# Performance work log

Hardware: AMD Instinct MI355X
Metric: run time of the kernel (lower is better)

## Reference

```python
import jax, jax.numpy as jnp
from jax import lax
import numpy as np


D_MODEL = 1024
BATCH = 32
SEQ = 2048
DEPTH = 2

HEAD_DIM = D_MODEL // 16
MIX_WIDTH = D_MODEL // 2
FOX_HEADS = MIX_WIDTH // HEAD_DIM
SWA_Q_HEADS = MIX_WIDTH // HEAD_DIM
SWA_KV_HEADS = 2
SWA_WINDOW = 128
MLSTM_HEADS = 4
MLSTM_HEAD_DIM = MIX_WIDTH // MLSTM_HEADS
CONV_WIDTH = 4
D_FF = 4 * D_MODEL
N_BRANCHES = 3
BLOCK = 128
ROPE_THETA = 10000.0
EPS = 1e-6

IN_SPLITS = (
    MIX_WIDTH, MIX_WIDTH, MIX_WIDTH, FOX_HEADS,
    SWA_Q_HEADS * HEAD_DIM, SWA_KV_HEADS * HEAD_DIM, SWA_KV_HEADS * HEAD_DIM,
    MIX_WIDTH, MIX_WIDTH, MIX_WIDTH, MLSTM_HEADS, MLSTM_HEADS, MIX_WIDTH,
    N_BRANCHES * D_MODEL,
)
IN_WIDTH = sum(IN_SPLITS)


def _rmsnorm(x, g):
    xf = x.astype(jnp.float32)
    y = xf * lax.rsqrt(jnp.mean(xf * xf, axis=-1, keepdims=True) + EPS)
    return (y * g.astype(jnp.float32)).astype(x.dtype)


def _rope_tables(seq, dim):
    inv = ROPE_THETA ** (-jnp.arange(0, dim, 2, dtype=jnp.float32) / dim)
    ang = jnp.arange(seq, dtype=jnp.float32)[:, None] * inv[None, :]
    return jnp.cos(ang), jnp.sin(ang)


def _rope(x, cos, sin):
    xf = x.astype(jnp.float32)
    x1, x2 = jnp.split(xf, 2, axis=-1)
    c = cos[None, :, None, :]
    s = sin[None, :, None, :]
    return jnp.concatenate([x1 * c - x2 * s, x1 * s + x2 * c], axis=-1).astype(x.dtype)


def _fox_attention(q, k, v, f_logit):
    B, S, H, Dh = q.shape
    nb = S // BLOCK
    scale = Dh ** -0.5
    c = jnp.cumsum(jax.nn.log_sigmoid(f_logit.astype(jnp.float32)), axis=1).transpose(0, 2, 1)
    qb = q.reshape(B, nb, BLOCK, H, Dh).transpose(1, 0, 2, 3, 4)
    cb = c.reshape(B, H, nb, BLOCK).transpose(2, 0, 1, 3)
    k_pos = jnp.arange(S)

    def one_block(args):
        i, qi, ci = args
        logits = jnp.einsum('bqhd,bshd->bhqs', qi, k, preferred_element_type=jnp.float32) * scale
        logits = logits + ci[..., :, None] - c[:, :, None, :]
        q_pos = i * BLOCK + jnp.arange(BLOCK)
        mask = k_pos[None, :] <= q_pos[:, None]
        p = jax.nn.softmax(jnp.where(mask, logits, -jnp.inf), axis=-1)
        return jnp.einsum('bhqs,bshd->bqhd', p.astype(v.dtype), v)

    out = lax.map(one_block, (jnp.arange(nb), qb, cb))
    return out.transpose(1, 0, 2, 3, 4).reshape(B, S, H * Dh)


def _swa_sink_attention(q, k, v, sinks):
    B, S, Hq, Dh = q.shape
    Hkv = k.shape[2]
    G = Hq // Hkv
    nb = S // BLOCK
    scale = Dh ** -0.5
    qb = q.reshape(B, nb, BLOCK, Hkv, G, Dh)

    def frame(t):
        tb = t.reshape(B, nb, BLOCK, Hkv, Dh)
        prev = jnp.pad(tb, ((0, 0), (1, 0), (0, 0), (0, 0), (0, 0)))[:, :-1]
        return jnp.concatenate([prev, tb], axis=2)

    kf, vf = frame(k), frame(v)
    logits = jnp.einsum('bnqhgd,bnkhd->bnhgqk', qb, kf, preferred_element_type=jnp.float32) * scale
    q_pos = jnp.arange(nb)[:, None, None] * BLOCK + jnp.arange(BLOCK)[None, :, None]
    k_pos = jnp.arange(nb)[:, None, None] * BLOCK - BLOCK + jnp.arange(2 * BLOCK)[None, None, :]
    mask = (k_pos <= q_pos) & (k_pos > q_pos - SWA_WINDOW) & (k_pos >= 0)
    logits = jnp.where(mask[None, :, None, None], logits, -jnp.inf)
    sink = jnp.broadcast_to(sinks.astype(jnp.float32).reshape(1, 1, Hkv, G, 1, 1), logits.shape[:-1] + (1,))
    p = jax.nn.softmax(jnp.concatenate([logits, sink], axis=-1), axis=-1)[..., :-1]
    out = jnp.einsum('bnhgqk,bnkhd->bnqhgd', p.astype(v.dtype), vf)
    return out.reshape(B, S, Hq * Dh)


def _causal_conv_silu(x, w, b):
    S = x.shape[1]
    W = w.shape[0]
    xp = jnp.pad(x, ((0, 0), (W - 1, 0), (0, 0)))
    y = b
    for j in range(W):
        y = y + xp[:, j:j + S] * w[j]
    return jax.nn.silu(y)


def _mlstm_chunkwise(q, k, v, i_logit, f_logit):
    B, S, H, Dh = q.shape
    L = BLOCK
    nc = S // L
    f32 = jnp.float32

    def chunks(t):
        return t.astype(f32).reshape(B, nc, L, H, -1).transpose(1, 0, 3, 2, 4)

    qc = chunks(q)
    kc = chunks(k) * (Dh ** -0.5)
    vc = chunks(v)
    ic = i_logit.astype(f32).reshape(B, nc, L, H).transpose(1, 0, 3, 2)
    bc = jnp.cumsum(jax.nn.log_sigmoid(f_logit.astype(f32)).reshape(B, nc, L, H).transpose(1, 0, 3, 2), axis=-1)
    causal = jnp.tril(jnp.ones((L, L), dtype=bool))

    def step(carry, xs):
        C, n, m = carry
        qi, ki, vi, ii, bi = xs
        a = bi + m[..., None]
        D = jnp.where(causal, bi[..., :, None] - bi[..., None, :] + ii[..., None, :], -jnp.inf)
        mt = jnp.maximum(a, jnp.max(D, axis=-1))
        w_inter = jnp.exp(a - mt)
        s = jnp.exp(D - mt[..., None]) * jnp.einsum('bhtd,bhsd->bhts', qi, ki)
        num = w_inter[..., None] * jnp.einsum('bhtd,bhde->bhte', qi, C) + jnp.einsum('bhts,bhse->bhte', s, vi)
        den = w_inter * jnp.einsum('bhtd,bhd->bht', qi, n) + jnp.sum(s, axis=-1)
        h = num / jnp.maximum(jnp.abs(den), jnp.exp(-mt))[..., None]
        bL = bi[..., -1]
        g = bL[..., None] - bi + ii
        m_new = jnp.maximum(bL + m, jnp.max(g, axis=-1))
        decay = jnp.exp(bL + m - m_new)
        wk = jnp.exp(g - m_new[..., None])
        C_new = decay[..., None, None] * C + jnp.einsum('bhs,bhsd,bhse->bhde', wk, ki, vi)
        n_new = decay[..., None] * n + jnp.einsum('bhs,bhsd->bhd', wk, ki)
        return (C_new, n_new, m_new), h

    init = (jnp.zeros((B, H, Dh, Dh), f32), jnp.zeros((B, H, Dh), f32), jnp.zeros((B, H), f32))
    _, hs = lax.scan(step, init, (qc, kc, vc, ic, bc))
    return hs.transpose(1, 0, 3, 2, 4).reshape(B, S, H, Dh)


def _hybrid_layer(x, cos, sin, norm_mix, w_in, fox_f_bias, fox_q_norm, fox_k_norm,
                  swa_q_norm, swa_k_norm, swa_sinks, conv_w, conv_b, mlstm_i_bias,
                  mlstm_f_bias, mlstm_out_norm, w_branch, w_out, norm_mlp, w_up, w_down):
    B, S, _ = x.shape
    h = _rmsnorm(x, norm_mix)
    u = jnp.einsum('bsd,de->bse', h, w_in)
    offsets = np.cumsum(IN_SPLITS)[:-1].tolist()
    fq, fk, fv, ff, sq, sk, sv, mq, mk, mv, mi, mf, mo, gl = jnp.split(u, offsets, axis=-1)

    def heads(t, n_heads):
        return t.reshape(B, S, n_heads, -1)

    y_fox = _fox_attention(_rmsnorm(heads(fq, FOX_HEADS), fox_q_norm),
                           _rmsnorm(heads(fk, FOX_HEADS), fox_k_norm),
                           heads(fv, FOX_HEADS), ff + fox_f_bias)
    sq = _rope(_rmsnorm(heads(sq, SWA_Q_HEADS), swa_q_norm), cos, sin)
    sk = _rope(_rmsnorm(heads(sk, SWA_KV_HEADS), swa_k_norm), cos, sin)
    y_swa = _swa_sink_attention(sq, sk, heads(sv, SWA_KV_HEADS), swa_sinks)
    qk = _causal_conv_silu(jnp.concatenate([mq, mk], axis=-1), conv_w, conv_b)
    mq, mk = jnp.split(qk, 2, axis=-1)
    hm = _mlstm_chunkwise(heads(mq, MLSTM_HEADS), heads(mk, MLSTM_HEADS), heads(mv, MLSTM_HEADS),
                          mi + mlstm_i_bias, mf + mlstm_f_bias)
    hm = _rmsnorm(hm, mlstm_out_norm.reshape(MLSTM_HEADS, MLSTM_HEAD_DIM)).reshape(B, S, MIX_WIDTH)
    y_mlstm = (hm * jax.nn.sigmoid(mo.astype(jnp.float32))).astype(x.dtype)

    gates = jax.nn.sigmoid(gl.reshape(B, S, N_BRANCHES, D_MODEL))
    merged = (gates[:, :, 0] * jnp.einsum('bsc,cd->bsd', y_fox, w_branch[0])
              + gates[:, :, 1] * jnp.einsum('bsc,cd->bsd', y_swa, w_branch[1])
              + gates[:, :, 2] * jnp.einsum('bsc,cd->bsd', y_mlstm, w_branch[2]))
    x = x + jnp.einsum('bsd,de->bse', merged, w_out)

    h2 = _rmsnorm(x, norm_mlp)
    act = jnp.square(jax.nn.relu(jnp.einsum('bsd,df->bsf', h2, w_up)))
    return x + jnp.einsum('bsf,fd->bsd', act, w_down)


def setup_inputs(seed: int = 0) -> dict:
    key = jax.random.key(seed)
    ks = jax.random.split(key, 20)
    f32 = jnp.float32
    nrm = lambda k, shape, s: jax.random.normal(k, shape, f32) * s
    gain = lambda k, shape: 1.0 + 0.05 * jax.random.normal(k, shape, f32)
    return {
        'x': nrm(ks[0], (BATCH, SEQ, D_MODEL), 1.0),
        'norm_mix': gain(ks[1], (DEPTH, D_MODEL)),
        'w_in': nrm(ks[2], (DEPTH, D_MODEL, IN_WIDTH), D_MODEL ** -0.5),
        'fox_f_bias': 3.0 + 0.5 * jax.random.normal(ks[3], (DEPTH, FOX_HEADS), f32),
        'fox_q_norm': gain(ks[4], (DEPTH, HEAD_DIM)),
        'fox_k_norm': gain(ks[5], (DEPTH, HEAD_DIM)),
        'swa_q_norm': gain(ks[6], (DEPTH, HEAD_DIM)),
        'swa_k_norm': gain(ks[7], (DEPTH, HEAD_DIM)),
        'swa_sinks': nrm(ks[8], (DEPTH, SWA_Q_HEADS), 0.5),
        'conv_w': nrm(ks[9], (DEPTH, CONV_WIDTH, 2 * MIX_WIDTH), CONV_WIDTH ** -0.5),
        'conv_b': nrm(ks[10], (DEPTH, 2 * MIX_WIDTH), 0.02),
        'mlstm_i_bias': nrm(ks[11], (DEPTH, MLSTM_HEADS), 0.1),
        'mlstm_f_bias': 3.0 + 0.5 * jax.random.normal(ks[12], (DEPTH, MLSTM_HEADS), f32),
        'mlstm_out_norm': gain(ks[13], (DEPTH, MIX_WIDTH)),
        'w_branch': nrm(ks[14], (DEPTH, N_BRANCHES, MIX_WIDTH, D_MODEL), MIX_WIDTH ** -0.5),
        'w_out': nrm(ks[15], (DEPTH, D_MODEL, D_MODEL), D_MODEL ** -0.5),
        'norm_mlp': gain(ks[16], (DEPTH, D_MODEL)),
        'w_up': nrm(ks[17], (DEPTH, D_MODEL, D_FF), D_MODEL ** -0.5),
        'w_down': nrm(ks[18], (DEPTH, D_FF, D_MODEL), D_FF ** -0.5),
    }


def reference(x, norm_mix, w_in, fox_f_bias, fox_q_norm, fox_k_norm, swa_q_norm, swa_k_norm,
              swa_sinks, conv_w, conv_b, mlstm_i_bias, mlstm_f_bias, mlstm_out_norm, w_branch,
              w_out, norm_mlp, w_up, w_down):
    S = x.shape[1]
    cos, sin = _rope_tables(S, HEAD_DIM)
    for l in range(DEPTH):
        x = _hybrid_layer(x, cos, sin, norm_mix[l], w_in[l], fox_f_bias[l], fox_q_norm[l],
                          fox_k_norm[l], swa_q_norm[l], swa_k_norm[l], swa_sinks[l], conv_w[l],
                          conv_b[l], mlstm_i_bias[l], mlstm_f_bias[l], mlstm_out_norm[l],
                          w_branch[l], w_out[l], norm_mlp[l], w_up[l], w_down[l])
    return x
```

## Files before the change

### kernel.hip

```cpp
#include <hip/hip_runtime.h>
#include <hip/hip_cooperative_groups.h>
#include <cstdio>
#include <cstdint>
#include <cmath>
namespace cg = cooperative_groups;
namespace pg8 {
#define PG8_LAS __attribute__((address_space(3)))
typedef unsigned short bf16_t;
typedef short bf16x8 __attribute__((ext_vector_type(8)));
typedef float f32x4 __attribute__((ext_vector_type(4)));
typedef unsigned u32x4 __attribute__((ext_vector_type(4)));
constexpr int BM = 256, BK = 64, HALF = 128, HTB = HALF * BK * 2  , STAGE_BYTES = 8 * HTB, NXCD = 8, WGM = 8;

__host__ __device__ __forceinline__ int lds_byte(int r, int c) { const int st = (r >> 4) * 2 + (c >> 5), rr = r & 15, cc = c & 31, ob = rr * 64 + cc * 2; return st * 1024 + (ob ^ (((ob >> 9) & 1) << 5)); }
__host__ __device__ __forceinline__ void stage_rc(int b, int& R, int& C) { const int st = b / 1024, sb = b % 1024, swz = sb ^ (((sb >> 9) & 1) << 5); R = (st >> 1) * 16 + swz / 64; C = (st & 1) * 32 + (swz % 64) / 2; }
__host__ __device__ __forceinline__ int perm32(int rho) { const int n = rho >> 4, i = rho & 15; return 8 * (i >> 2) + 4 * n + (i & 3); }

struct Unit { int pm, pn; };
struct Gemm { const bf16_t* A; const bf16_t* Bt; int M, N, K; };

struct StaticOrder {
    int nM, nN, nwg, G, c;
    __host__ __device__ void init(int M, int N, int G_, int c_) { nM = M / BM; nN = N / BM; nwg = nM * nN; G = G_; c = c_; }
    __host__ __device__ bool next(int i, Unit& u) const {
        const long L = (long)i * G + c; if (L >= nwg) return false;
        int wgid = (int)L; { const int q = nwg / NXCD, r = nwg % NXCD, xcd = wgid % NXCD, off = wgid / NXCD; wgid = (xcd < r ? xcd * (q + 1) : r * (q + 1) + (xcd - r) * q) + off; }
        const int nig = WGM * nN, gid = wgid / nig, fm = gid * WGM, gsz = (nM - fm) < WGM ? (nM - fm) : WGM;
        u.pm = fm + ((wgid % nig) % gsz); u.pn = (wgid % nig) / gsz; return true;
    }
    __device__ __forceinline__ void a_ready(const Unit&) const {}
    __device__ __forceinline__ void done(const Unit&) const {}
};


typedef unsigned u32x2 __attribute__((ext_vector_type(2)));
typedef float f32x2_t __attribute__((ext_vector_type(2)));
typedef __bf16 bf16x2_t __attribute__((ext_vector_type(2)));
__device__ __forceinline__ unsigned pk2(float lo, float hi) { f32x2_t v = {lo, hi}; bf16x2_t b = __builtin_convertvector(v, bf16x2_t); return __builtin_bit_cast(unsigned, b); }
__device__ __forceinline__ float bflo(unsigned w) { return __uint_as_float(w << 16); }
__device__ __forceinline__ float bfhi(unsigned w) { return __uint_as_float(w & 0xffff0000u); }
__device__ __forceinline__ float sigm(float x) { return __builtin_amdgcn_rcpf(1.f + __expf(-x)); }
__device__ __forceinline__ float rowscale(const float* rs, int row) {
    const f32x4* p = (const f32x4*)(rs + (size_t)row * 16);
    const f32x4 a = p[0], b = p[1], c = p[2], d = p[3];
    const float s = ((a[0] + a[1]) + (a[2] + a[3])) + ((b[0] + b[1]) + (b[2] + b[3])) + ((c[0] + c[1]) + (c[2] + c[3])) + ((d[0] + d[1]) + (d[2] + d[3]));
    return rsqrtf(s * (1.f / 1024.f) + 1e-6f);
}
struct EpiA {
    static constexpr bool PERM = true, AFTER_DRAIN = false;
    int mode, sub; const float* rs; bf16_t* out; int ldo; float* sg; const bf16_t* gate; int ldg; float* tmp;
    __device__ __forceinline__ void operator()(const f32x4 (&acc)[2][2][4][2], const Unit& u, int wr, int wc, int fr, int fq) const {
        const int row0 = u.pm * BM + wr * 64 + fr, colb = u.pn * BM + wc * 32 + 8 * fq;
#pragma unroll
        for (int ai = 0; ai < 2; ++ai)
#pragma unroll
            for (int m = 0; m < 4; ++m) {
                const int row = row0 + ai * HALF + m * 16;
                float rsv = 1.f; if (mode != 1) rsv = rowscale(rs, row);
#pragma unroll
                for (int bj = 0; bj < 2; ++bj) {
                    const int col = colb + bj * HALF;
                    f32x4 v0 = acc[ai][bj][m][0] * rsv, v1 = acc[ai][bj][m][1] * rsv;
                    if (mode == 0) {
                        if (u.pn == 29) {
                            if (bj == 0 && wc == 0 && fq < 2) { float* q = sg + (size_t)row * 16 + 8 * fq; *(f32x4*)q = v0; *(f32x4*)(q + 4) = v1; }
                        } else {
                            if (u.pn >= 17) {
#pragma unroll
                                for (int e = 0; e < 4; ++e) { v0[e] = sigm(v0[e]); v1[e] = sigm(v1[e]); }
                            }
                            u32x4 w; w.x = pk2(v0[0], v0[1]); w.y = pk2(v0[2], v0[3]); w.z = pk2(v1[0], v1[1]); w.w = pk2(v1[2], v1[3]);
                            *(u32x4*)(out + (size_t)row * ldo + col) = w;
                        }
                    } else if (mode == 1) {
                        const u32x4 g = *(const u32x4*)(gate + (size_t)row * ldg + col);
                        f32x4 p0 = {v0[0] * bflo(g.x), v0[1] * bfhi(g.x), v0[2] * bflo(g.y), v0[3] * bfhi(g.y)};
                        f32x4 p1 = {v1[0] * bflo(g.z), v1[1] * bfhi(g.z), v1[2] * bflo(g.w), v1[3] * bfhi(g.w)};
                        float* tp = tmp + (size_t)row * 1024 + col;
                        if (sub == 0) { *(f32x4*)tp = p0; *(f32x4*)(tp + 4) = p1; }
                        else if (sub == 1) { *(f32x4*)tp = *(const f32x4*)tp + p0; *(f32x4*)(tp + 4) = *(const f32x4*)(tp + 4) + p1; }
                        else { p0 = p0 + *(const f32x4*)tp; p1 = p1 + *(const f32x4*)(tp + 4);
                            u32x4 w; w.x = pk2(p0[0], p0[1]); w.y = pk2(p0[2], p0[3]); w.z = pk2(p1[0], p1[1]); w.w = pk2(p1[2], p1[3]);
                            *(u32x4*)(out + (size_t)row * ldo + col) = w; }
                    } else {
#pragma unroll
                        for (int e = 0; e < 4; ++e) { const float a = fmaxf(v0[e], 0.f), b = fmaxf(v1[e], 0.f); v0[e] = a * a; v1[e] = b * b; }
                        u32x4 w; w.x = pk2(v0[0], v0[1]); w.y = pk2(v0[2], v0[3]); w.z = pk2(v1[0], v1[1]); w.w = pk2(v1[2], v1[3]);
                        *(u32x4*)(out + (size_t)row * ldo + col) = w;
                    }
                }
            }
    }
};
struct EpiB {
    static constexpr bool PERM = false, AFTER_DRAIN = false;
    const float* resid; float* out; bf16_t* xb; float* rs;
    __device__ __forceinline__ void operator()(const f32x4 (&acc)[2][2][4][2], const Unit& u, int wr, int wc, int fr, int fq) const {
        const int row0 = u.pm * BM + wr * 64 + fr, colb = u.pn * BM + wc * 32 + 4 * fq;
#pragma unroll
        for (int ai = 0; ai < 2; ++ai)
#pragma unroll
            for (int m = 0; m < 4; ++m) {
                const int row = row0 + ai * HALF + m * 16; float ss = 0.f;
#pragma unroll
                for (int bj = 0; bj < 2; ++bj)
#pragma unroll
                    for (int n = 0; n < 2; ++n) {
                        const size_t off = (size_t)row * 1024 + colb + bj * HALF + n * 16;
                        const f32x4 x = *(const f32x4*)(resid + off) + acc[ai][bj][m][n];
                        *(f32x4*)(out + off) = x;
                        u32x2 w; w.x = pk2(x[0], x[1]); w.y = pk2(x[2], x[3]); *(u32x2*)(xb + off) = w;
                        ss += (x[0] * x[0] + x[1] * x[1]) + (x[2] * x[2] + x[3] * x[3]);
                    }
                ss += __shfl_xor(ss, 16); ss += __shfl_xor(ss, 32);
                if (fq == 0) rs[(size_t)row * 16 + u.pn * 4 + wc] = ss;
            }
    }
};

struct EpiM {
    static constexpr bool PERM = true, AFTER_DRAIN = false;
    int nM; bf16_t* out; const bf16_t* gate; int ldg; float* tmp;
    __device__ __forceinline__ void operator()(const f32x4 (&acc)[2][2][4][2], const Unit& u, int wr, int wc, int fr, int fq) const {
        const int sub = u.pn >> 2, pm = u.pm - sub * nM, pn = u.pn & 3;
        const int row0 = pm * BM + wr * 64 + fr, colb = pn * BM + wc * 32 + 8 * fq;
        const bf16_t* gb = gate + sub * 1024;
#pragma unroll
        for (int ai = 0; ai < 2; ++ai)
#pragma unroll
            for (int m = 0; m < 4; ++m) {
                const int row = row0 + ai * HALF + m * 16;
#pragma unroll
                for (int bj = 0; bj < 2; ++bj) {
                    const int col = colb + bj * HALF;
                    const f32x4 v0 = acc[ai][bj][m][0], v1 = acc[ai][bj][m][1];
                    const u32x4 g = *(const u32x4*)(gb + (size_t)row * ldg + col);
                    f32x4 p0 = {v0[0] * bflo(g.x), v0[1] * bfhi(g.x), v0[2] * bflo(g.y), v0[3] * bfhi(g.y)};
                    f32x4 p1 = {v1[0] * bflo(g.z), v1[1] * bfhi(g.z), v1[2] * bflo(g.w), v1[3] * bfhi(g.w)};
                    float* tp = tmp + (size_t)row * 1024 + col;
                    if (sub == 0) { *(f32x4*)tp = p0; *(f32x4*)(tp + 4) = p1; }
                    else if (sub == 1) { *(f32x4*)tp = *(const f32x4*)tp + p0; *(f32x4*)(tp + 4) = *(const f32x4*)(tp + 4) + p1; }
// ... 393 lines not shown
__device__ __forceinline__ void attn_qtile(const bf16_t* __restrict__ Q, const bf16_t* __restrict__ K, int kpitch, const bf16_t* __restrict__ VT,
                                           const float* __restrict__ C, float sink2, bf16_t* __restrict__ Y, int qt, int lane) {
    const int r = lane & 31, hh = lane >> 5;
    const int pr = ((r >> 2) & 1) * 16 + ((r >> 4) & 1) * 8 + ((r >> 3) & 1) * 4 + (r & 3);
    const int q0 = qt * 32;
    bf16x8 qf[4];
#pragma unroll
    for (int st = 0; st < 4; ++st) qf[st] = *(const bf16x8*)(Q + (size_t)(q0 + r) * 512 + 16 * st + 8 * hh);
    float cq = 0.f; if (!SWA) cq = C[q0 + r];
    float m = -1e30f, lsum = 0.f;
    f32x16 o0, o1;
#pragma unroll
    for (int i = 0; i < 16; ++i) { o0[i] = 0.f; o1[i] = 0.f; }
    const int kt_lo = SWA ? (qt > 4 ? qt - 4 : 0) : 0;
#define ATT_LOAD(KF, VF, CK, kt_) do { const int k0_ = (kt_) * 32; \
        _Pragma("unroll") for (int st = 0; st < 4; ++st) KF[st] = *(const bf16x8*)(K + (size_t)(k0_ + pr) * kpitch + 16 * st + 8 * hh); \
        _Pragma("unroll") for (int dh = 0; dh < 2; ++dh) _Pragma("unroll") for (int s2 = 0; s2 < 2; ++s2) VF[dh][s2] = *(const bf16x8*)(VT + (size_t)(dh * 32 + r) * SEQ + k0_ + 16 * hh + 8 * s2); \
        if (!SWA) { _Pragma("unroll") for (int g = 0; g < 4; ++g) CK[g] = *(const f32x4*)(C + k0_ + 16 * hh + 4 * g); } } while (0)
    bf16x8 kfn[4], vfn[2][2]; f32x4 ckn[4];
#pragma unroll
    for (int g = 0; g < 4; ++g) ckn[g] = (f32x4){0.f, 0.f, 0.f, 0.f};
    ATT_LOAD(kfn, vfn, ckn, kt_lo);
    for (int kt = kt_lo; kt <= qt; ++kt) {
        bf16x8 kf[4], vf[2][2]; f32x4 ckc[4];
#pragma unroll
        for (int st = 0; st < 4; ++st) kf[st] = kfn[st];
#pragma unroll
        for (int dh = 0; dh < 2; ++dh) { vf[dh][0] = vfn[dh][0]; vf[dh][1] = vfn[dh][1]; }
#pragma unroll
        for (int g = 0; g < 4; ++g) ckc[g] = ckn[g];
        if (kt < qt) ATT_LOAD(kfn, vfn, ckn, kt + 1);
        f32x16 sc;
#pragma unroll
        for (int i = 0; i < 16; ++i) sc[i] = 0.f;
#pragma unroll
        for (int st = 0; st < 4; ++st) sc = MFMA32(kf[st], qf[st], sc);
        if (!SWA) {
#pragma unroll
            for (int g = 0; g < 4; ++g) { const f32x4 ck = ckc[g];
#pragma unroll
                for (int e = 0; e < 4; ++e) sc[4 * g + e] += cq - ck[e]; }
        }
        if (kt == qt) {
#pragma unroll
            for (int i = 0; i < 16; ++i) if (16 * hh + i > r) sc[i] = -INFINITY;
        }
        if (SWA && kt == qt - 4) {
#pragma unroll
            for (int i = 0; i < 16; ++i) if (16 * hh + i <= r) sc[i] = -INFINITY;
        }
        float tm = sc[0];
#pragma unroll
        for (int i = 1; i < 16; ++i) tm = fmaxf(tm, sc[i]);
        tm = fmaxf(tm, __shfl_xor(tm, 32));
        const float mn = fmaxf(m, tm), alpha = __builtin_amdgcn_exp2f(m - mn);
        m = mn;
        float ps = 0.f;
#pragma unroll
        for (int i = 0; i < 16; ++i) { sc[i] = __builtin_amdgcn_exp2f(sc[i] - mn); ps += sc[i]; }
        lsum = lsum * alpha + ps;
#pragma unroll
        for (int i = 0; i < 16; ++i) { o0[i] *= alpha; o1[i] *= alpha; }
        u32x4 pw0, pw1;
        pw0.x = pk2(sc[0], sc[1]); pw0.y = pk2(sc[2], sc[3]); pw0.z = pk2(sc[4], sc[5]); pw0.w = pk2(sc[6], sc[7]);
        pw1.x = pk2(sc[8], sc[9]); pw1.y = pk2(sc[10], sc[11]); pw1.z = pk2(sc[12], sc[13]); pw1.w = pk2(sc[14], sc[15]);
        const bf16x8 pf0 = __builtin_bit_cast(bf16x8, pw0), pf1 = __builtin_bit_cast(bf16x8, pw1);
        o0 = MFMA32(vf[0][0], pf0, o0); o0 = MFMA32(vf[0][1], pf1, o0);
        o1 = MFMA32(vf[1][0], pf0, o1); o1 = MFMA32(vf[1][1], pf1, o1);
    }
    float lt = lsum + __shfl_xor(lsum, 32);
    if (SWA) lt += __builtin_amdgcn_exp2f(sink2 - m);
    const float inv = 1.f / lt;
    bf16_t* yrow = Y + (size_t)(q0 + r) * 512 + 4 * hh;
#pragma unroll
    for (int g = 0; g < 4; ++g) {
        u32x2 a, c;
        a.x = pk2(o0[4 * g] * inv, o0[4 * g + 1] * inv); a.y = pk2(o0[4 * g + 2] * inv, o0[4 * g + 3] * inv);
        c.x = pk2(o1[4 * g] * inv, o1[4 * g + 1] * inv); c.y = pk2(o1[4 * g + 2] * inv, o1[4 * g + 3] * inv);
        *(u32x2*)(yrow + 8 * g) = a; *(u32x2*)(yrow + 32 + 8 * g) = c;
    }
}
constexpr int AT_SLOT = 10240, AT_K = 0, AT_V = 4608, AT_C = 9728;
template <bool SWA>
__device__ __forceinline__ void attn_block(LAS unsigned char* lds, const bf16_t* __restrict__ Q, const bf16_t* __restrict__ K, int kpitch, const bf16_t* __restrict__ VT,
                                           const float* __restrict__ C, float sink2, bf16_t* __restrict__ Y, int qt, int t_lo, int t_hi, int wave, int lane) {
    const int r = lane & 31, hh = lane >> 5;
    const int pr = ((r >> 2) & 1) * 16 + ((r >> 4) & 1) * 8 + ((r >> 3) & 1) * 4 + (r & 3);
    const int q0 = qt * 32;
    const bool isK = wave < 4; const int chunk = (wave & 3) * 64 + lane;
    const bf16_t* gsrc = isK ? K + (size_t)(chunk >> 3) * kpitch + (chunk & 7) * 8 : VT + (size_t)(chunk >> 2) * SEQ + (chunk & 3) * 8;
    const int gstep = isK ? 32 * kpitch : 32;
    const int ldst = isK ? AT_K + (chunk >> 3) * 144 + (chunk & 7) * 16 : AT_V + (chunk >> 2) * 80 + (chunk & 3) * 16;
    const bool doC = !SWA && wave == 0 && lane < 8;
#define AB_LD(t_) (*(const u32x4*)(gsrc + (size_t)((t_) < t_hi ? (t_) : t_hi) * gstep))
#define AB_LDC(t_) (*(const u32x4*)(C + ((t_) < t_hi ? (t_) : t_hi) * 32 + lane * 4))
#define AB_WR(t_, v_, c_) do { LAS unsigned char* sl_ = lds + ((t_) % 3) * AT_SLOT; *(LAS u32x4*)(sl_ + ldst) = (v_); if (doC) *(LAS u32x4*)(sl_ + AT_C + lane * 16) = (c_); } while (0)
    u32x4 sa = AB_LD(t_lo), s0 = AB_LD(t_lo + 1), s1 = AB_LD(t_lo + 2), s2;
    u32x4 ca = {0u, 0u, 0u, 0u}, c0 = ca, c1 = ca, c2 = ca;
    if (doC) { ca = AB_LDC(t_lo); c0 = AB_LDC(t_lo + 1); c1 = AB_LDC(t_lo + 2); }
    bf16x8 qf[4];
#pragma unroll
    for (int st = 0; st < 4; ++st) qf[st] = *(const bf16x8*)(Q + (size_t)(q0 + r) * 512 + 16 * st + 8 * hh);
    float cq = 0.f; if (!SWA) cq = C[q0 + r];
    float m = -1e30f, lsum = 0.f;
    f32x16 o0, o1;
#pragma unroll
    for (int i = 0; i < 16; ++i) { o0[i] = 0.f; o1[i] = 0.f; }
    AB_WR(t_lo, sa, ca);
    for (int t = t_lo; t <= t_hi; ++t) {
        s2 = AB_LD(t + 3); if (doC) c2 = AB_LDC(t + 3);
        if (t + 1 <= t_hi) AB_WR(t + 1, s0, c0);
        s0 = s1; s1 = s2; c0 = c1; c1 = c2;
        __syncthreads();
        const bool active = SWA ? (t <= qt && t >= qt - 4) : (t <= qt);
        if (active) {
            const LAS unsigned char* sl = lds + (t % 3) * AT_SLOT;
            bf16x8 kf[4], vf[2][2]; f32x4 ckv[4];
#pragma unroll
            for (int st = 0; st < 4; ++st) kf[st] = *(const LAS bf16x8*)(sl + AT_K + pr * 144 + 32 * st + 16 * hh);
            if (!SWA) {
#pragma unroll
                for (int g = 0; g < 4; ++g) ckv[g] = *(const LAS f32x4*)(sl + AT_C + 64 * hh + 16 * g);
            }
#pragma unroll
            for (int dh = 0; dh < 2; ++dh)
#pragma unroll
                for (int s = 0; s < 2; ++s) vf[dh][s] = *(const LAS bf16x8*)(sl + AT_V + (dh * 32 + r) * 80 + 32 * hh + 16 * s);
            __builtin_amdgcn_sched_barrier(0);
            f32x16 sc;
#pragma unroll
            for (int i = 0; i < 16; ++i) sc[i] = 0.f;
#pragma unroll
            for (int st = 0; st < 4; ++st) sc = MFMA32(kf[st], qf[st], sc);
            if (!SWA) {
#pragma unroll
                for (int g = 0; g < 4; ++g) { const f32x4 ck = ckv[g];
#pragma unroll
                    for (int e = 0; e < 4; ++e) sc[4 * g + e] += cq - ck[e]; }
            }
            if (t == qt) {
#pragma unroll
                for (int i = 0; i < 16; ++i) if (16 * hh + i > r) sc[i] = -INFINITY;
            }
            if (SWA && t == qt - 4) {
#pragma unroll
                for (int i = 0; i < 16; ++i) if (16 * hh + i <= r) sc[i] = -INFINITY;
            }
            float tm = sc[0];
#pragma unroll
            for (int i = 1; i < 16; ++i) tm = fmaxf(tm, sc[i]);
            tm = fmaxf(tm, __shfl_xor(tm, 32));
            if (__any(tm > m)) {
                const float mn = fmaxf(m, tm), alpha = __builtin_amdgcn_exp2f(m - mn);
                m = mn; lsum *= alpha;
#pragma unroll
                for (int i = 0; i < 16; ++i) { o0[i] *= alpha; o1[i] *= alpha; }
            }
            float ps = 0.f;
#pragma unroll
            for (int i = 0; i < 16; ++i) { sc[i] = __builtin_amdgcn_exp2f(sc[i] - m); ps += sc[i]; }
            lsum += ps;
            u32x4 pw0, pw1;
            pw0.x = pk2(sc[0], sc[1]); pw0.y = pk2(sc[2], sc[3]); pw0.z = pk2(sc[4], sc[5]); pw0.w = pk2(sc[6], sc[7]);
            pw1.x = pk2(sc[8], sc[9]); pw1.y = pk2(sc[10], sc[11]); pw1.z = pk2(sc[12], sc[13]); pw1.w = pk2(sc[14], sc[15]);
            const bf16x8 pf0 = __builtin_bit_cast(bf16x8, pw0), pf1 = __builtin_bit_cast(bf16x8, pw1);
            o0 = MFMA32(vf[0][0], pf0, o0); o0 = MFMA32(vf[0][1], pf1, o0);
            o1 = MFMA32(vf[1][0], pf0, o1); o1 = MFMA32(vf[1][1], pf1, o1);
        }
    }
    __syncthreads();
#undef AB_LD
#undef AB_LDC
#undef AB_WR
    float lt = lsum + __shfl_xor(lsum, 32);
    if (SWA) lt += __builtin_amdgcn_exp2f(sink2 - m);
    const float inv = 1.f / lt;
    bf16_t* yrow = Y + (size_t)(q0 + r) * 512 + 4 * hh;
#pragma unroll
    for (int g = 0; g < 4; ++g) {
        u32x2 a, c;
        a.x = pk2(o0[4 * g] * inv, o0[4 * g + 1] * inv); a.y = pk2(o0[4 * g + 2] * inv, o0[4 * g + 3] * inv);
        c.x = pk2(o1[4 * g] * inv, o1[4 * g + 1] * inv); c.y = pk2(o1[4 * g + 2] * inv, o1[4 * g + 3] * inv);
        *(u32x2*)(yrow + 8 * g) = a; *(u32x2*)(yrow + 32 + 8 * g) = c;
    }
}
__device__ __forceinline__ void m1_item(unsigned char* ws, int it, int lane) {
    const int r = lane & 31, hh = lane >> 5;
    const int dvt = it & 3, c = (it >> 2) & 15, bh = it >> 6;
    const bf16_t* VTp = (const bf16_t*)(ws + O_MVT) + ((size_t)bh * 128 + dvt * 32 + r) * SEQ + c * 128 + 8 * hh;
    const bf16_t* KTp = (const bf16_t*)(ws + O_KT) + ((size_t)bh * 128 + r) * SEQ + c * 128 + 8 * hh;
    const float* MPp = (const float*)(ws + O_MP) + (size_t)bh * SEQ + c * 128 + 8 * hh;
    const float mx = ((const float*)(ws + O_MCH))[(bh * 16 + c) * 4 + 1];
    f32x16 acc[4];
#pragma unroll
    for (int d = 0; d < 4; ++d)
#pragma unroll
        for (int i = 0; i < 16; ++i) acc[d][i] = 0.f;
    float dn[4] = {0.f, 0.f, 0.f, 0.f};
#pragma unroll 1
    for (int st = 0; st < 8; ++st) {
        const bf16x8 vf = *(const bf16x8*)(VTp + 16 * st);
        const f32x4 pa = *(const f32x4*)(MPp + 16 * st), pb = *(const f32x4*)(MPp + 16 * st + 4);
        float wk[8];
#pragma unroll
        for (int e = 0; e < 4; ++e) { wk[e] = __expf(pa[e] - mx); wk[4 + e] = __expf(pb[e] - mx); }
#pragma unroll
        for (int d = 0; d < 4; ++d) {
            const u32x4 kr = *(const u32x4*)(KTp + (size_t)d * 32 * SEQ + 16 * st);
            const float k0 = bflo(kr.x) * wk[0], k1 = bfhi(kr.x) * wk[1], k2 = bflo(kr.y) * wk[2], k3 = bfhi(kr.y) * wk[3];
            const float k4 = bflo(kr.z) * wk[4], k5 = bfhi(kr.z) * wk[5], k6 = bflo(kr.w) * wk[6], k7 = bfhi(kr.w) * wk[7];
            dn[d] += ((k0 + k1) + (k2 + k3)) + ((k4 + k5) + (k6 + k7));
            u32x4 kw; kw.x = pk2(k0, k1); kw.y = pk2(k2, k3); kw.z = pk2(k4, k5); kw.w = pk2(k6, k7);
            acc[d] = MFMA32(vf, __builtin_bit_cast(bf16x8, kw), acc[d]);
        }
    }
    bf16_t* DCT = (bf16_t*)(ws + O_DCT) + (size_t)(bh * 16 + c) * 16384;
#pragma unroll
    for (int d = 0; d < 4; ++d) {
#pragma unroll
        for (int g4 = 0; g4 < 4; ++g4) { int og = (dvt * 32 + 8 * g4 + 4 * hh) * 128 + d * 32 + r; asm volatile("" : "+v"(og)); bf16_t* pg = DCT + og;
            pg[0] = (bf16_t)pk2(acc[d][4 * g4], 0.f); pg[128] = (bf16_t)pk2(acc[d][4 * g4 + 1], 0.f); pg[256] = (bf16_t)pk2(acc[d][4 * g4 + 2], 0.f); pg[384] = (bf16_t)pk2(acc[d][4 * g4 + 3], 0.f); }
        const float t = dn[d] + __shfl_xor(dn[d], 32);
        if (dvt == 0 && hh == 0) ((float*)(ws + O_DN))[(bh * 16 + c) * 128 + d * 32 + r] = t;
    }
}
__device__ __forceinline__ void phase_m2(unsigned char* ws, int gtid, int NT) {
    const float* MCH = (const float*)(ws + O_MCH);
    for (int e = gtid; e < BG * 4 * 8192; e += NT) {
        const int bh = e >> 13, pp = e & 8191;
        float c0 = 0.f, c1 = 0.f;
        for (int c = 0; c < 16; ++c) {
            const size_t off = (size_t)(bh * 16 + c) * 16384 + 2 * pp;
            *(unsigned*)((bf16_t*)(ws + O_CT) + off) = pk2(c0, c1);
            const float dec = MCH[(bh * 16 + c) * 4 + 2]; const unsigned d = *(const unsigned*)((const bf16_t*)(ws + O_DCT) + off);
            c0 = dec * c0 + bflo(d); c1 = dec * c1 + bfhi(d);
        }
    }
    for (int e = gtid; e < BG * 4 * 128; e += NT) {
        const int bh = e >> 7, dk = e & 127; float n = 0.f;
        for (int c = 0; c < 16; ++c) { const size_t off = (size_t)(bh * 16 + c) * 128 + dk; ((float*)(ws + O_NN))[off] = n; n = MCH[(bh * 16 + c) * 4 + 2] * n + ((const float*)(ws + O_DN))[off]; }
    }
}
__device__ __forceinline__ void m3_item(unsigned char* ws, int l, int it, int lane) {
    const int r = lane & 31, hh = lane >> 5;
    const int pr = ((r >> 2) & 1) * 16 + ((r >> 4) & 1) * 8 + ((r >> 3) & 1) * 4 + (r & 3);
    const int tt = 3 - (it & 3), c = (it >> 2) & 15, bh = it >> 6, b = bh >> 2, h = bh & 3;
    const int ts = c * 128 + tt * 32 + r;
    const size_t trow = (size_t)b * SEQ + ts;
    bf16x8 qf[8];
    const bf16_t* Qp = (const bf16_t*)(ws + O_MQC) + trow * 512 + h * 128 + 8 * hh;
#pragma unroll
    for (int k = 0; k < 8; ++k) qf[k] = *(const bf16x8*)(Qp + 16 * k);
    const float Et = ((const float*)(ws + O_ME))[(size_t)bh * SEQ + ts], bt = ((const float*)(ws + O_MBT))[(size_t)bh * SEQ + ts];
    const float mc = ((const float*)(ws + O_MCH))[(bh * 16 + c) * 4];
    const float winter = __expf(mc - Et);
    f32x16 acc[4];
#pragma unroll
    for (int d = 0; d < 4; ++d)
#pragma unroll
        for (int i = 0; i < 16; ++i) acc[d][i] = 0.f;
    const bf16_t* CTp = (const bf16_t*)(ws + O_CT) + (size_t)(bh * 16 + c) * 16384 + (size_t)r * 128 + 8 * hh;
    const float* NNp = (const float*)(ws + O_NN) + (size_t)(bh * 16 + c) * 128 + 8 * hh;
    float qn = 0.f;
#pragma unroll
    for (int k = 0; k < 8; ++k) {
#pragma unroll
        for (int d = 0; d < 4; ++d) acc[d] = MFMA32(*(const bf16x8*)(CTp + (size_t)d * 32 * 128 + 16 * k), qf[k], acc[d]);
        const f32x4 na = *(const f32x4*)(NNp + 16 * k), nb = *(const f32x4*)(NNp + 16 * k + 4);
        const u32x4 qw = __builtin_bit_cast(u32x4, qf[k]);
        qn += bflo(qw.x) * na[0] + bfhi(qw.x) * na[1] + bflo(qw.y) * na[2] + bfhi(qw.y) * na[3] + bflo(qw.z) * nb[0] + bfhi(qw.z) * nb[1] + bflo(qw.w) * nb[2] + bfhi(qw.w) * nb[3];
        asm volatile("" ::: "memory");
    }
    qn += __shfl_xor(qn, 32);
#pragma unroll
    for (int d = 0; d < 4; ++d)
#pragma unroll
        for (int i = 0; i < 16; ++i) acc[d][i] *= winter;
    float dpart = 0.f;
    const bf16_t* Kb = (const bf16_t*)(ws + O_MKC) + ((size_t)b * SEQ + c * 128 + pr) * 512 + h * 128 + 8 * hh;
    const bf16_t* Vb = (const bf16_t*)(ws + O_MVT) + ((size_t)bh * 128 + r) * SEQ + c * 128 + 16 * hh;
    const float* MPb = (const float*)(ws + O_MP) + (size_t)bh * SEQ + c * 128 + 16 * hh;
    for (int st = 0; st <= tt; ++st) {
        f32x16 sc;
#pragma unroll
        for (int i = 0; i < 16; ++i) sc[i] = 0.f;
#pragma unroll
        for (int k = 0; k < 8; ++k) { sc = MFMA32(*(const bf16x8*)(Kb + (size_t)st * 32 * 512 + 16 * k), qf[k], sc); if (k == 3) asm volatile("" ::: "memory"); }
        asm volatile("" ::: "memory");
#pragma unroll
        for (int g = 0; g < 4; ++g) { const f32x4 pv = *(const f32x4*)(MPb + st * 32 + 4 * g);
#pragma unroll
            for (int e = 0; e < 4; ++e) { const int i = 4 * g + e;
                const bool ok = (st < tt) || (16 * hh + i <= r);
                const float w = ok ? __expf(pv[e] - Et) : 0.f;
                sc[i] = ok ? sc[i] * w : 0.f; dpart += sc[i]; } }
        u32x4 pw0, pw1;
        pw0.x = pk2(sc[0], sc[1]); pw0.y = pk2(sc[2], sc[3]); pw0.z = pk2(sc[4], sc[5]); pw0.w = pk2(sc[6], sc[7]);
        pw1.x = pk2(sc[8], sc[9]); pw1.y = pk2(sc[10], sc[11]); pw1.z = pk2(sc[12], sc[13]); pw1.w = pk2(sc[14], sc[15]);
        const bf16x8 pf0 = __builtin_bit_cast(bf16x8, pw0), pf1 = __builtin_bit_cast(bf16x8, pw1);
#pragma unroll
        for (int d = 0; d < 4; ++d) {
            acc[d] = MFMA32(*(const bf16x8*)(Vb + (size_t)d * 32 * SEQ + st * 32), pf0, acc[d]);
            acc[d] = MFMA32(*(const bf16x8*)(Vb + (size_t)d * 32 * SEQ + st * 32 + 8), pf1, acc[d]);
            if (d == 1) asm volatile("" ::: "memory");
        }
    }
    const float den = winter * qn + (dpart + __shfl_xor(dpart, 32));
    const float dinv = 1.f / fmaxf(fabsf(den), __expf(-(bt + Et)));
    float ss = 0.f;
#pragma unroll
    for (int d = 0; d < 4; ++d)
#pragma unroll
        for (int i = 0; i < 16; ++i) { acc[d][i] *= dinv; ss += acc[d][i] * acc[d][i]; }
    ss += __shfl_xor(ss, 32);
    const float rn = rsqrtf(ss * (1.f / 128.f) + EPS);
    const float* onorm = (const float*)(ws + O_PAR) + PAR_ON + l * 512 + h * 128 + 4 * hh;
    const bf16_t* mo = (const bf16_t*)(ws + O_U) + trow * LDU + UC_MO + h * 128 + 4 * hh;
    bf16_t* y = (bf16_t*)(ws + O_Y) + (size_t)2 * MG * 512 + trow * 512 + h * 128 + 4 * hh;
// ... 219 lines not shown
```

Baseline: 8.398 ms.

## Split rowscale loads across lanes, unroll attention pipeline, vectorize mLSTM chunk scan

The GEMM epilogue now has each lane load one quarter of the 16 partial sums per row and reduce them with shuffles, replacing the loop where every lane read all 64 bytes per row. The attention loop is unrolled by three with fixed LDS slot indices and rotating registers, which removes the modulo-3 slot arithmetic and the register shuffling. The phase_m2 chunk scan now processes 8 bf16 elements per thread with 16-byte loads and stores, and it preloads all 15 chunk deltas and decays before the recurrence. These changes raise register pressure and code size.

```diff
diff --git a/kernel.hip b/kernel.hip
--- a/kernel.hip
+++ b/kernel.hip
@@ -51,12 +51,29 @@
     int mode, sub; const float* rs; bf16_t* out; int ldo; float* sg; const bf16_t* gate; int ldg; float* tmp;
     __device__ __forceinline__ void operator()(const f32x4 (&acc)[2][2][4][2], const Unit& u, int wr, int wc, int fr, int fq) const {
         const int row0 = u.pm * BM + wr * 64 + fr, colb = u.pn * BM + wc * 32 + 8 * fq;
+        float rsv8[2][4];
+        if (mode != 1) {
+            f32x4 part[2][4];
+#pragma unroll
+            for (int ai = 0; ai < 2; ++ai)
+#pragma unroll
+                for (int m = 0; m < 4; ++m) part[ai][m] = *(const f32x4*)(rs + (size_t)(row0 + ai * HALF + m * 16) * 16 + 4 * fq);
+#pragma unroll
+            for (int ai = 0; ai < 2; ++ai)
+#pragma unroll
+                for (int m = 0; m < 4; ++m) { float sp = (part[ai][m][0] + part[ai][m][1]) + (part[ai][m][2] + part[ai][m][3]); sp += __shfl_xor(sp, 16); sp += __shfl_xor(sp, 32); rsv8[ai][m] = rsqrtf(sp * (1.f / 1024.f) + 1e-6f); }
+        } else {
+#pragma unroll
+            for (int ai = 0; ai < 2; ++ai)
+#pragma unroll
+                for (int m = 0; m < 4; ++m) rsv8[ai][m] = 1.f;
+        }
 #pragma unroll
         for (int ai = 0; ai < 2; ++ai)
 #pragma unroll
             for (int m = 0; m < 4; ++m) {
                 const int row = row0 + ai * HALF + m * 16;
-                float rsv = 1.f; if (mode != 1) rsv = rowscale(rs, row);
+                const float rsv = rsv8[ai][m];
 #pragma unroll
                 for (int bj = 0; bj < 2; ++bj) {
                     const int col = colb + bj * HALF;
@@ -616,6 +633,61 @@
 }
 constexpr int AT_SLOT = 10240, AT_K = 0, AT_V = 4608, AT_C = 9728;
 template <bool SWA>
+__device__ __forceinline__ void attn_compute(const LAS unsigned char* sl, const bf16x8 (&qf)[4], float cq, float& m, float& lsum, f32x16& o0, f32x16& o1,
+                                             bool diag, bool wedge, int pr, int r, int hh) {
+    bf16x8 kf[4], vf[2][2]; f32x4 ckv[4];
+#pragma unroll
+    for (int st = 0; st < 4; ++st) kf[st] = *(const LAS bf16x8*)(sl + AT_K + pr * 144 + 32 * st + 16 * hh);
+    if (!SWA) {
+#pragma unroll
+        for (int g = 0; g < 4; ++g) ckv[g] = *(const LAS f32x4*)(sl + AT_C + 64 * hh + 16 * g);
+    }
+#pragma unroll
+    for (int dh = 0; dh < 2; ++dh)
+#pragma unroll
+        for (int s = 0; s < 2; ++s) vf[dh][s] = *(const LAS bf16x8*)(sl + AT_V + (dh * 32 + r) * 80 + 32 * hh + 16 * s);
+    __builtin_amdgcn_sched_barrier(0);
+    f32x16 sc;
+#pragma unroll
+    for (int i = 0; i < 16; ++i) sc[i] = 0.f;
+#pragma unroll
+    for (int st = 0; st < 4; ++st) sc = MFMA32(kf[st], qf[st], sc);
+    if (!SWA) {
+#pragma unroll
+        for (int g = 0; g < 4; ++g)
+#pragma unroll
+            for (int e = 0; e < 4; ++e) sc[4 * g + e] += cq - ckv[g][e];
+    }
+    if (diag) {
+#pragma unroll
+        for (int i = 0; i < 16; ++i) if (16 * hh + i > r) sc[i] = -INFINITY;
+    }
+    if (SWA && wedge) {
+#pragma unroll
+        for (int i = 0; i < 16; ++i) if (16 * hh + i <= r) sc[i] = -INFINITY;
+    }
+    float tm = sc[0];
+#pragma unroll
+    for (int i = 1; i < 16; ++i) tm = fmaxf(tm, sc[i]);
+    tm = fmaxf(tm, __shfl_xor(tm, 32));
+    if (__any(tm > m)) {
+        const float mn = fmaxf(m, tm), alpha = __builtin_amdgcn_exp2f(m - mn);
+        m = mn; lsum *= alpha;
+#pragma unroll
+        for (int i = 0; i < 16; ++i) { o0[i] *= alpha; o1[i] *= alpha; }
+    }
+    float ps = 0.f;
+#pragma unroll
+    for (int i = 0; i < 16; ++i) { sc[i] = __builtin_amdgcn_exp2f(sc[i] - m); ps += sc[i]; }
+    lsum += ps;
+    u32x4 pw0, pw1;
+    pw0.x = pk2(sc[0], sc[1]); pw0.y = pk2(sc[2], sc[3]); pw0.z = pk2(sc[4], sc[5]); pw0.w = pk2(sc[6], sc[7]);
+    pw1.x = pk2(sc[8], sc[9]); pw1.y = pk2(sc[10], sc[11]); pw1.z = pk2(sc[12], sc[13]); pw1.w = pk2(sc[14], sc[15]);
+    const bf16x8 pf0 = __builtin_bit_cast(bf16x8, pw0), pf1 = __builtin_bit_cast(bf16x8, pw1);
+    o0 = MFMA32(vf[0][0], pf0, o0); o0 = MFMA32(vf[0][1], pf1, o0);
+    o1 = MFMA32(vf[1][0], pf0, o1); o1 = MFMA32(vf[1][1], pf1, o1);
+}
+template <bool SWA>
 __device__ __forceinline__ void attn_block(LAS unsigned char* lds, const bf16_t* __restrict__ Q, const bf16_t* __restrict__ K, int kpitch, const bf16_t* __restrict__ VT,
                                            const float* __restrict__ C, float sink2, bf16_t* __restrict__ Y, int qt, int t_lo, int t_hi, int wave, int lane) {
     const int r = lane & 31, hh = lane >> 5;
@@ -628,10 +700,10 @@
     const bool doC = !SWA && wave == 0 && lane < 8;
 #define AB_LD(t_) (*(const u32x4*)(gsrc + (size_t)((t_) < t_hi ? (t_) : t_hi) * gstep))
 #define AB_LDC(t_) (*(const u32x4*)(C + ((t_) < t_hi ? (t_) : t_hi) * 32 + lane * 4))
-#define AB_WR(t_, v_, c_) do { LAS unsigned char* sl_ = lds + ((t_) % 3) * AT_SLOT; *(LAS u32x4*)(sl_ + ldst) = (v_); if (doC) *(LAS u32x4*)(sl_ + AT_C + lane * 16) = (c_); } while (0)
-    u32x4 sa = AB_LD(t_lo), s0 = AB_LD(t_lo + 1), s1 = AB_LD(t_lo + 2), s2;
-    u32x4 ca = {0u, 0u, 0u, 0u}, c0 = ca, c1 = ca, c2 = ca;
-    if (doC) { ca = AB_LDC(t_lo); c0 = AB_LDC(t_lo + 1); c1 = AB_LDC(t_lo + 2); }
+#define AB_WR(slot_, v_, c_) do { LAS unsigned char* sl_ = lds + (slot_) * AT_SLOT; *(LAS u32x4*)(sl_ + ldst) = (v_); if (doC) *(LAS u32x4*)(sl_ + AT_C + lane * 16) = (c_); } while (0)
+    u32x4 R0 = AB_LD(t_lo), R1 = AB_LD(t_lo + 1), R2 = AB_LD(t_lo + 2);
+    u32x4 C0 = {0u, 0u, 0u, 0u}, C1 = C0, C2 = C0;
+    if (doC) { C0 = AB_LDC(t_lo); C1 = AB_LDC(t_lo + 1); C2 = AB_LDC(t_lo + 2); }
     bf16x8 qf[4];
 #pragma unroll
     for (int st = 0; st < 4; ++st) qf[st] = *(const bf16x8*)(Q + (size_t)(q0 + r) * 512 + 16 * st + 8 * hh);
@@ -640,69 +712,23 @@
     f32x16 o0, o1;
 #pragma unroll
     for (int i = 0; i < 16; ++i) { o0[i] = 0.f; o1[i] = 0.f; }
-    AB_WR(t_lo, sa, ca);
-    for (int t = t_lo; t <= t_hi; ++t) {
-        s2 = AB_LD(t + 3); if (doC) c2 = AB_LDC(t + 3);
-        if (t + 1 <= t_hi) AB_WR(t + 1, s0, c0);
-        s0 = s1; s1 = s2; c0 = c1; c1 = c2;
-        __syncthreads();
-        const bool active = SWA ? (t <= qt && t >= qt - 4) : (t <= qt);
-        if (active) {
-            const LAS unsigned char* sl = lds + (t % 3) * AT_SLOT;
-            bf16x8 kf[4], vf[2][2]; f32x4 ckv[4];
-#pragma unroll
-            for (int st = 0; st < 4; ++st) kf[st] = *(const LAS bf16x8*)(sl + AT_K + pr * 144 + 32 * st + 16 * hh);
-            if (!SWA) {
-#pragma unroll
-                for (int g = 0; g < 4; ++g) ckv[g] = *(const LAS f32x4*)(sl + AT_C + 64 * hh + 16 * g);
-            }
-#pragma unroll
-            for (int dh = 0; dh < 2; ++dh)
-#pragma unroll
-                for (int s = 0; s < 2; ++s) vf[dh][s] = *(const LAS bf16x8*)(sl + AT_V + (dh * 32 + r) * 80 + 32 * hh + 16 * s);
-            __builtin_amdgcn_sched_barrier(0);
-            f32x16 sc;
-#pragma unroll
-            for (int i = 0; i < 16; ++i) sc[i] = 0.f;
-#pragma unroll
-            for (int st = 0; st < 4; ++st) sc = MFMA32(kf[st], qf[st], sc);
-            if (!SWA) {
-#pragma unroll
-                for (int g = 0; g < 4; ++g) { const f32x4 ck = ckv[g];
-#pragma unroll
-                    for (int e = 0; e < 4; ++e) sc[4 * g + e] += cq - ck[e]; }
-            }
-            if (t == qt) {
-#pragma unroll
-                for (int i = 0; i < 16; ++i) if (16 * hh + i > r) sc[i] = -INFINITY;
-            }
-            if (SWA && t == qt - 4) {
-#pragma unroll
-                for (int i = 0; i < 16; ++i) if (16 * hh + i <= r) sc[i] = -INFINITY;
-            }
-            float tm = sc[0];
-#pragma unroll
-            for (int i = 1; i < 16; ++i) tm = fmaxf(tm, sc[i]);
-            tm = fmaxf(tm, __shfl_xor(tm, 32));
-            if (__any(tm > m)) {
-                const float mn = fmaxf(m, tm), alpha = __builtin_amdgcn_exp2f(m - mn);
-                m = mn; lsum *= alpha;
-#pragma unroll
-                for (int i = 0; i < 16; ++i) { o0[i] *= alpha; o1[i] *= alpha; }
-            }
-            float ps = 0.f;
-#pragma unroll
-            for (int i = 0; i < 16; ++i) { sc[i] = __builtin_amdgcn_exp2f(sc[i] - m); ps += sc[i]; }
-            lsum += ps;
-            u32x4 pw0, pw1;
-            pw0.x = pk2(sc[0], sc[1]); pw0.y = pk2(sc[2], sc[3]); pw0.z = pk2(sc[4], sc[5]); pw0.w = pk2(sc[6], sc[7]);
-            pw1.x = pk2(sc[8], sc[9]); pw1.y = pk2(sc[10], sc[11]); pw1.z = pk2(sc[12], sc[13]); pw1.w = pk2(sc[14], sc[15]);
-            const bf16x8 pf0 = __builtin_bit_cast(bf16x8, pw0), pf1 = __builtin_bit_cast(bf16x8, pw1);
-            o0 = MFMA32(vf[0][0], pf0, o0); o0 = MFMA32(vf[0][1], pf1, o0);
-            o1 = MFMA32(vf[1][0], pf0, o1); o1 = MFMA32(vf[1][1], pf1, o1);
-        }
+    AB_WR(0, R0, C0);
+#define AB_ITER(t_, RL, CL, RW, CW, SLOT_CUR, SLOT_NEXT) do { \
+        RL = AB_LD((t_) + 3); if (doC) CL = AB_LDC((t_) + 3); \
+        if ((t_) + 1 <= t_hi) AB_WR(SLOT_NEXT, RW, CW); \
+        __syncthreads(); \
+        const bool active_ = SWA ? ((t_) <= qt && (t_) >= qt - 4) : ((t_) <= qt); \
+        if (active_) attn_compute<SWA>(lds + (SLOT_CUR) * AT_SLOT, qf, cq, m, lsum, o0, o1, (t_) == qt, (t_) == qt - 4, pr, r, hh); \
+    } while (0)
+    for (int t = t_lo; t <= t_hi; t += 3) {
+        AB_ITER(t, R0, C0, R1, C1, 0, 1);
+        if (t + 1 > t_hi) break;
+        AB_ITER(t + 1, R1, C1, R2, C2, 1, 2);
+        if (t + 2 > t_hi) break;
+        AB_ITER(t + 2, R2, C2, R0, C0, 2, 0);
     }
     __syncthreads();
+#undef AB_ITER
 #undef AB_LD
 #undef AB_LDC
 #undef AB_WR
@@ -760,14 +786,21 @@
 }
 __device__ __forceinline__ void phase_m2(unsigned char* ws, int gtid, int NT) {
     const float* MCH = (const float*)(ws + O_MCH);
-    for (int e = gtid; e < BG * 4 * 8192; e += NT) {
-        const int bh = e >> 13, pp = e & 8191;
-        float c0 = 0.f, c1 = 0.f;
-        for (int c = 0; c < 16; ++c) {
-            const size_t off = (size_t)(bh * 16 + c) * 16384 + 2 * pp;
-            *(unsigned*)((bf16_t*)(ws + O_CT) + off) = pk2(c0, c1);
-            const float dec = MCH[(bh * 16 + c) * 4 + 2]; const unsigned d = *(const unsigned*)((const bf16_t*)(ws + O_DCT) + off);
-            c0 = dec * c0 + bflo(d); c1 = dec * c1 + bfhi(d);
+    for (int e = gtid; e < BG * 4 * 2048; e += NT) {
+        const int bh = e >> 11, pp = e & 2047;
+        const bf16_t* src = (const bf16_t*)(ws + O_DCT) + (size_t)bh * 16 * 16384 + 8 * pp;
+        bf16_t* dst = (bf16_t*)(ws + O_CT) + (size_t)bh * 16 * 16384 + 8 * pp;
+        u32x4 d[15]; float dec[15];
+#pragma unroll
+        for (int c = 0; c < 15; ++c) { d[c] = *(const u32x4*)(src + (size_t)c * 16384); dec[c] = MCH[(bh * 16 + c) * 4 + 2]; }
+        float cs[8] = {0.f, 0.f, 0.f, 0.f, 0.f, 0.f, 0.f, 0.f};
+        *(u32x4*)dst = (u32x4){0u, 0u, 0u, 0u};
+#pragma unroll
+        for (int c = 0; c < 15; ++c) {
+            cs[0] = dec[c] * cs[0] + bflo(d[c].x); cs[1] = dec[c] * cs[1] + bfhi(d[c].x); cs[2] = dec[c] * cs[2] + bflo(d[c].y); cs[3] = dec[c] * cs[3] + bfhi(d[c].y);
+            cs[4] = dec[c] * cs[4] + bflo(d[c].z); cs[5] = dec[c] * cs[5] + bfhi(d[c].z); cs[6] = dec[c] * cs[6] + bflo(d[c].w); cs[7] = dec[c] * cs[7] + bfhi(d[c].w);
+            u32x4 o; o.x = pk2(cs[0], cs[1]); o.y = pk2(cs[2], cs[3]); o.z = pk2(cs[4], cs[5]); o.w = pk2(cs[6], cs[7]);
+            *(u32x4*)(dst + (size_t)(c + 1) * 16384) = o;
         }
     }
     for (int e = gtid; e < BG * 4 * 128; e += NT) {
```

Measured after the change: 8.203 ms. -2.3%, faster.
